# Kernel tuning notes

Measured on AMD Instinct MI355X. Metric: run time of the kernel, lower is better.

Reference implementation:

```python
"""Hybrid decoder trunk: DEPTH layers, each a single sandwich-normalised mixer sub-layer with four parallel head groups.

Each layer computes
  h = RMSNorm_pre(x) @ W_in                 (one combined input projection, columns partitioned among all groups + SiLU gate path)
  A: sliding-window (128) grouped-query softmax attention with per-head sinks, NoPE, banded 128-blocks
  B: short gated conv  y = B * conv3(C * x_in)  (causal depthwise width-3)
  C: multi-head latent attention (low-rank q / kv compression, decoupled rotary key), causal, 128-query blocks
  D: stick-breaking attention (sigmoid breaks, log-space cumulative sums, strictly causal, NoPE), 128-query blocks
  y = concat_g RMSNorm_g(out_g) * silu(gate)
  x <- x + RMSNorm_post(y @ W_out)
Inputs: x (BATCH, SEQ, D_MODEL) float32, positions (BATCH, SEQ) int32, per-layer stacked weights.
Output: (BATCH, SEQ, D_MODEL).
"""
import jax, jax.numpy as jnp
from jax import lax
import numpy as np

D_MODEL = 1024
BATCH = 2
SEQ = 8192
DEPTH = 2

BLOCK = 128
NORM_EPS = 1e-6
SWA_WINDOW = 128
SWA_HEADS = 4
SWA_KV_HEADS = 2
SWA_HEAD_DIM = 64
CONV_WIDTH = 256
CONV_K = 3
MLA_HEADS = 4
MLA_Q_RANK = 256
MLA_KV_RANK = 128
MLA_NOPE_DIM = 64
MLA_ROPE_DIM = 32
MLA_V_DIM = 64
ROPE_THETA = 10000.0
SB_HEADS = 4
SB_HEAD_DIM = 64
GROUP_WIDTH = 256
N_GROUPS = 4
D_MIX = GROUP_WIDTH * N_GROUPS

A_Q = SWA_HEADS * SWA_HEAD_DIM
A_KV = SWA_KV_HEADS * SWA_HEAD_DIM
SB_W = SB_HEADS * SB_HEAD_DIM
IN_SIZES = (A_Q, A_KV, A_KV,
            CONV_WIDTH, CONV_WIDTH, CONV_WIDTH,
            MLA_Q_RANK, MLA_KV_RANK, MLA_ROPE_DIM,
            SB_W, SB_W, SB_W,
            D_MIX)
D_IN = int(sum(IN_SIZES))
SPLIT_IDX = [int(v) for v in np.cumsum(IN_SIZES)[:-1]]


def rmsnorm(x, g):
    x32 = x.astype(jnp.float32)
    y = x32 * lax.rsqrt(jnp.mean(x32 * x32, axis=-1, keepdims=True) + NORM_EPS)
    return (y * g.astype(jnp.float32)).astype(x.dtype)


def to_blocks(t):
    b, s = t.shape[:2]
    t = t.reshape((b, s // BLOCK, BLOCK) + t.shape[2:])
    return jnp.moveaxis(t, 1, 0)


def from_blocks(t):
    t = jnp.moveaxis(t, 0, 1)
    return t.reshape((t.shape[0], t.shape[1] * t.shape[2]) + t.shape[3:])


def rope(x, pos):
    half = x.shape[-1] // 2
    freqs = ROPE_THETA ** (-jnp.arange(half, dtype=jnp.float32) / half)
    ang = pos.astype(jnp.float32)[..., None] * freqs
    ang = ang.reshape(ang.shape[:2] + (1,) * (x.ndim - 3) + (half,))
    cos, sin = jnp.cos(ang), jnp.sin(ang)
    x32 = x.astype(jnp.float32)
    x1, x2 = x32[..., :half], x32[..., half:]
    return jnp.concatenate([x1 * cos - x2 * sin, x1 * sin + x2 * cos], axis=-1).astype(x.dtype)


def swa_sink_attention(q, k, v, sinks):
    b, s, h, d = q.shape
    kvh = k.shape[2]
    g = h // kvh
    nb = s // BLOCK
    qb = q.reshape(b, nb, BLOCK, kvh, g, d).astype(jnp.float32)
    kb = k.reshape(b, nb, BLOCK, kvh, d).astype(jnp.float32)
    vb = v.reshape(b, nb, BLOCK, kvh, d).astype(jnp.float32)
    prev = lambda t: jnp.concatenate([jnp.zeros_like(t[:, :1]), t[:, :-1]], axis=1)
    kk = jnp.concatenate([prev(kb), kb], axis=2)
    vv = jnp.concatenate([prev(vb), vb], axis=2)
    scores = jnp.einsum('bnqhgd,bnkhd->bnhgqk', qb, kk) * (d ** -0.5)
    qi = jnp.arange(BLOCK)[:, None]
    kj = jnp.arange(2 * BLOCK)[None, :]
    diff = qi + BLOCK - kj
    blk = jnp.arange(nb)[:, None, None]
    valid = (diff >= 0) & (diff < SWA_WINDOW) & (blk * BLOCK + kj - BLOCK >= 0)
    scores = jnp.where(valid[None, :, None, None], scores, -jnp.inf)
    sink = jnp.broadcast_to(sinks.astype(jnp.float32).reshape(1, 1, kvh, g, 1, 1), scores.shape[:-1] + (1,))
    probs = jax.nn.softmax(jnp.concatenate([scores, sink], axis=-1), axis=-1)[..., :-1]
    out = jnp.einsum('bnhgqk,bnkhd->bnqhgd', probs, vv)
    return out.reshape(b, s, h * d).astype(q.dtype)


def short_gated_conv(bg, cg, xin, conv_w, conv_b):
    u = cg * xin
    y = lax.conv_general_dilated(u, conv_w[:, None, :], window_strides=(1,),
                                 padding=[(CONV_K - 1, 0)],
                                 dimension_numbers=('NWC', 'WIO', 'NWC'),
                                 feature_group_count=u.shape[-1])
    return bg * (y + conv_b)


def causal_softmax_attention(q, k, v):
    b, s, h, dk = q.shape
    scale = dk ** -0.5
    kf = k.astype(jnp.float32)
    vf = v.astype(jnp.float32)
    kpos = jnp.arange(s)

    def step(args):
        qblk, i = args
        sc = jnp.einsum('bqhd,bkhd->bhqk', qblk.astype(jnp.float32), kf) * scale
        qpos = i * BLOCK + jnp.arange(BLOCK)
        sc = jnp.where(kpos[None, :] <= qpos[:, None], sc, -jnp.inf)
        p = jax.nn.softmax(sc, axis=-1)
        return jnp.einsum('bhqk,bkhd->bqhd', p, vf)

    out = lax.map(step, (to_blocks(q), jnp.arange(s // BLOCK)))
    return from_blocks(out).reshape(b, s, -1).astype(q.dtype)


def mla(cq, ckv, kr, pos, g_q, w_uq, g_kv, w_ukv):
    b, s, _ = cq.shape
    q = (rmsnorm(cq, g_q) @ w_uq).reshape(b, s, MLA_HEADS, MLA_NOPE_DIM + MLA_ROPE_DIM)
    q = jnp.concatenate([q[..., :MLA_NOPE_DIM], rope(q[..., MLA_NOPE_DIM:], pos)], axis=-1)
    kv = (rmsnorm(ckv, g_kv) @ w_ukv).reshape(b, s, MLA_HEADS, MLA_NOPE_DIM + MLA_V_DIM)
    k_nope, v = kv[..., :MLA_NOPE_DIM], kv[..., MLA_NOPE_DIM:]
    k_rope = jnp.broadcast_to(rope(kr, pos)[:, :, None, :], (b, s, MLA_HEADS, MLA_ROPE_DIM))
    k = jnp.concatenate([k_nope, k_rope], axis=-1)
    return causal_softmax_attention(q, k, v)


def stick_breaking_attention(q, k, v):
    b, s, h, d = q.shape
    scale = d ** -0.5
    kf = k.astype(jnp.float32)
    vf = v.astype(jnp.float32)
    kpos = jnp.arange(s)

    def step(args):
        qblk, i = args
        z = jnp.einsum('bqhd,bkhd->bhqk', qblk.astype(jnp.float32), kf) * scale
        qpos = i * BLOCK + jnp.arange(BLOCK)
        mask = kpos[None, :] < qpos[:, None]
        log_keep = jnp.where(mask, jax.nn.log_sigmoid(-z), 0.0)
        after = lax.cumsum(log_keep, axis=3, reverse=True) - log_keep
        a = jnp.where(mask, jnp.exp(jax.nn.log_sigmoid(z) + after), 0.0)
        return jnp.einsum('bhqk,bkhd->bqhd', a, vf)

    out = lax.map(step, (to_blocks(q), jnp.arange(s // BLOCK)))
    return from_blocks(out).reshape(b, s, -1).astype(q.dtype)


def hybrid_layer(x, pos, g_pre, w_in, sinks, conv_w, conv_b, g_cq, w_uq, g_ckv, w_ukv, g_grp, w_out, g_post):
    b, s, _ = x.shape
    h = rmsnorm(x, g_pre) @ w_in
    (a_q, a_k, a_v, b_b, b_c, b_x, c_q, c_kv, c_kr, d_q, d_k, d_v, gate) = jnp.split(h, SPLIT_IDX, axis=-1)
    ya = swa_sink_attention(a_q.reshape(b, s, SWA_HEADS, SWA_HEAD_DIM),
                            a_k.reshape(b, s, SWA_KV_HEADS, SWA_HEAD_DIM),
                            a_v.reshape(b, s, SWA_KV_HEADS, SWA_HEAD_DIM), sinks)
    yb = short_gated_conv(b_b, b_c, b_x, conv_w, conv_b)
    yc = mla(c_q, c_kv, c_kr, pos, g_cq, w_uq, g_ckv, w_ukv)
    yd = stick_breaking_attention(d_q.reshape(b, s, SB_HEADS, SB_HEAD_DIM),
                                  d_k.reshape(b, s, SB_HEADS, SB_HEAD_DIM),
                                  d_v.reshape(b, s, SB_HEADS, SB_HEAD_DIM))
    y = jnp.stack([ya, yb, yc, yd], axis=2)
    y = rmsnorm(y, g_grp.reshape(N_GROUPS, GROUP_WIDTH)).reshape(b, s, D_MIX)
    y = y * jax.nn.silu(gate)
    return x + rmsnorm(y @ w_out, g_post)


def setup_inputs(seed: int = 0) -> dict:
    key = jax.random.key(seed)
    ks = jax.random.split(key, 16)
    f32 = jnp.float32
    nrm = lambda k, shape, scale: jax.random.normal(k, shape, f32) * scale
    gain = lambda k, shape: 1.0 + 0.02 * jax.random.normal(k, shape, f32)
    x = jax.random.normal(ks[0], (BATCH, SEQ, D_MODEL), f32)
    positions = jnp.broadcast_to(jnp.arange(SEQ, dtype=jnp.int32)[None, :], (BATCH, SEQ))
    return {
        "x": x,
        "positions": positions,
        "norm_pre": gain(ks[1], (DEPTH, D_MODEL)),
        "w_in": nrm(ks[2], (DEPTH, D_MODEL, D_IN), D_MODEL ** -0.5),
        "attn_sinks": nrm(ks[3], (DEPTH, SWA_HEADS), 0.5),
        "conv_w": nrm(ks[4], (DEPTH, CONV_K, CONV_WIDTH), CONV_K ** -0.5),
        "conv_b": nrm(ks[5], (DEPTH, CONV_WIDTH), 0.01),
        "mla_q_norm": gain(ks[6], (DEPTH, MLA_Q_RANK)),
        "mla_w_uq": nrm(ks[7], (DEPTH, MLA_Q_RANK, MLA_HEADS * (MLA_NOPE_DIM + MLA_ROPE_DIM)), MLA_Q_RANK ** -0.5),
        "mla_kv_norm": gain(ks[8], (DEPTH, MLA_KV_RANK)),
        "mla_w_ukv": nrm(ks[9], (DEPTH, MLA_KV_RANK, MLA_HEADS * (MLA_NOPE_DIM + MLA_V_DIM)), MLA_KV_RANK ** -0.5),
        "group_norm": gain(ks[10], (DEPTH, D_MIX)),
        "w_out": nrm(ks[11], (DEPTH, D_MIX, D_MODEL), D_MIX ** -0.5),
        "norm_post": gain(ks[12], (DEPTH, D_MODEL)),
    }


def reference(x, positions, norm_pre, w_in, attn_sinks, conv_w, conv_b, mla_q_norm, mla_w_uq,
              mla_kv_norm, mla_w_ukv, group_norm, w_out, norm_post):
    for l in range(DEPTH):
        x = hybrid_layer(x, positions, norm_pre[l], w_in[l], attn_sinks[l], conv_w[l], conv_b[l],
                         mla_q_norm[l], mla_w_uq[l], mla_kv_norm[l], mla_w_ukv[l],
                         group_norm[l], w_out[l], norm_post[l])
    return x
```

## Files before the change

### kernel.hip

```cpp
#include <hip/hip_runtime.h>
#include <hip/hip_cooperative_groups.h>
#include <cstdio>
#include <cstdint>
#include <cmath>
namespace pg8 {
#define PG8_LAS __attribute__((address_space(3)))
typedef unsigned short bf16_t;
typedef short bf16x8 __attribute__((ext_vector_type(8)));
typedef float f32x4 __attribute__((ext_vector_type(4)));
typedef unsigned u32x4 __attribute__((ext_vector_type(4)));
constexpr int BM = 256, BK = 64, HALF = 128, HTB = HALF * BK * 2  , STAGE_BYTES = 8 * HTB, NXCD = 8, WGM = 8;

__host__ __device__ __forceinline__ int lds_byte(int r, int c) { const int st = (r >> 4) * 2 + (c >> 5), rr = r & 15, cc = c & 31, ob = rr * 64 + cc * 2; return st * 1024 + (ob ^ (((ob >> 9) & 1) << 5)); }
__host__ __device__ __forceinline__ void stage_rc(int b, int& R, int& C) { const int st = b / 1024, sb = b % 1024, swz = sb ^ (((sb >> 9) & 1) << 5); R = (st >> 1) * 16 + swz / 64; C = (st & 1) * 32 + (swz % 64) / 2; }
__host__ __device__ __forceinline__ int perm32(int rho) { const int n = rho >> 4, i = rho & 15; return 8 * (i >> 2) + 4 * n + (i & 3); }

struct Unit { int pm, pn; };
struct Gemm { const bf16_t* A; const bf16_t* Bt; int M, N, K; };

struct StaticOrder {
    int nM, nN, nwg, G, c;
    __host__ __device__ void init(int M, int N, int G_, int c_) { nM = M / BM; nN = N / BM; nwg = nM * nN; G = G_; c = c_; }
    __host__ __device__ bool next(int i, Unit& u) const {
        const long L = (long)i * G + c; if (L >= nwg) return false;
// ... 166 lines not shown
#endif
#ifndef MK_REP_K
#define MK_REP_K -1
#endif
#ifndef MK_REP_N
#define MK_REP_N 1
#endif
namespace mk {
using pg8::bf16_t; using pg8::bf16x8; using pg8::f32x4; using pg8::u32x4;
typedef float f32x16 __attribute__((ext_vector_type(16)));
typedef unsigned u32x2 __attribute__((ext_vector_type(2)));
typedef float f32x2_t __attribute__((ext_vector_type(2)));
typedef __bf16 bf16x2_t __attribute__((ext_vector_type(2)));
#define LAS __attribute__((address_space(3)))
#define MFMA32(a, b, c) __builtin_amdgcn_mfma_f32_32x32x16_bf16((a), (b), (c), 0, 0, 0)

constexpr int M_TOK = 16384, SEQ = 8192, DM = 1024, DIN = 3488, DINP = 3584, NLAYER = 2;
constexpr int C_AQ = 0, C_AK = 256, C_AV = 384, C_BB = 512, C_BC = 768, C_BX = 1024, C_CQ = 1280, C_CKV = 1536, C_CKR = 1664,
              C_DQ = 1696, C_DK = 1952, C_DV = 2208, C_GATE = 2464;
constexpr float EPS = 1e-6f, LOG2E = 1.4426950408889634f;
constexpr float SC64 = 0.125f * LOG2E;
constexpr float QSC_MLA = 0.10206207261596575f * LOG2E;
constexpr int NWAVES = 8, NTHREADS = 512;
constexpr int LDS_BYTES = 122880 + 8 * 4096 + 1024;

constexpr size_t MiB = 1u << 20;
constexpr size_t WS_CTL = 0, CTL_BYTES = 65536;
constexpr int CW_BAR = 1024;
constexpr size_t WS_WIN = 1 * MiB;
constexpr size_t WS_WOUT = 15 * MiB;
constexpr size_t WS_WUQ = 19 * MiB;
constexpr size_t WS_WUKV = 19 * MiB + 512 * 1024;
constexpr size_t WS_XN = 32 * MiB;
constexpr size_t WS_H = 64 * MiB;
constexpr size_t WS_QC = 176 * MiB;
constexpr size_t WS_KC = 188 * MiB;
constexpr size_t WS_VTC = 200 * MiB;
constexpr size_t WS_VTA = 208 * MiB;
constexpr size_t WS_VTD = 212 * MiB;
constexpr size_t WS_Y = 220 * MiB;
constexpr size_t WS_END = 252 * MiB;

struct Params {
    const float* x; const int* pos; const float* norm_pre; const float* w_in; const float* sinks; const float* conv_w; const float* conv_b;
    const float* g_cq; const float* w_uq; const float* g_ckv; const float* w_ukv; const float* g_grp; const float* w_out; const float* g_post;
    float* out; unsigned char* ws; int ph_lo, ph_hi;
};

__device__ __forceinline__ unsigned pk2(float lo, float hi) { f32x2_t v = {lo, hi}; bf16x2_t b = __builtin_convertvector(v, bf16x2_t); return __builtin_bit_cast(unsigned, b); }
__device__ __forceinline__ float bf2f(short s) { return __uint_as_float(((unsigned)(unsigned short)s) << 16); }
__device__ __forceinline__ float bflo(unsigned u) { return __uint_as_float(u << 16); }
__device__ __forceinline__ float bfhi(unsigned u) { return __uint_as_float(u & 0xffff0000u); }
__device__ __forceinline__ bf16_t f2bf(float f) { return (bf16_t)(pk2(f, 0.f) & 0xffffu); }
__device__ __forceinline__ int crow(int i, int h) { return (i & 3) + 8 * (i >> 2) + 4 * h; }
__device__ __forceinline__ float ex2(float x) { return __builtin_amdgcn_exp2f(x); }
__device__ __forceinline__ float lg2(float x) { return __builtin_amdgcn_logf(x); }
__device__ __forceinline__ float wave_sum(float v) {
#pragma unroll
    for (int o = 1; o < 64; o <<= 1) v += __shfl_xor(v, o);
    return v;
}
__device__ __forceinline__ bf16x8 pack8(const float* e) {
    u32x4 w; w.x = pk2(e[0], e[1]); w.y = pk2(e[2], e[3]); w.z = pk2(e[4], e[5]); w.w = pk2(e[6], e[7]);
    return __builtin_bit_cast(bf16x8, w);
}

__device__ __forceinline__ void conv_wT(const float* __restrict__ W, int K, int N, int NP, const float* __restrict__ gain, bf16_t* __restrict__ dst,
                                        int a0, int a1, int b0, int b1, float sc, int gtid, int gthreads) {
    const int k8n = K / 8; const int items = NP * k8n;
#pragma unroll 2
    for (int it = gtid; it < items; it += gthreads) {
        const int n = it % NP, k8 = it / NP;
        u32x4 o = {0u, 0u, 0u, 0u};
        if (n < N) {
            const float cs = ((n >= a0 && n < a1) || (n >= b0 && n < b1)) ? sc : 1.f;
            float v[8];
#pragma unroll
            for (int j = 0; j < 8; ++j) v[j] = W[(size_t)(k8 * 8 + j) * N + n] * gain[k8 * 8 + j] * cs;
            o.x = pk2(v[0], v[1]); o.y = pk2(v[2], v[3]); o.z = pk2(v[4], v[5]); o.w = pk2(v[6], v[7]);
        }
        *(u32x4*)(dst + (size_t)n * K + k8 * 8) = o;
    }
}
__device__ __forceinline__ void rms_row_to_bf16(const float* __restrict__ xrow, bf16_t* __restrict__ orow, int lane) {
    f32x4 v[4]; float s = 0.f;
#pragma unroll
    for (int j = 0; j < 4; ++j) { v[j] = ((const f32x4*)xrow)[lane + 64 * j]; s += (v[j].x * v[j].x + v[j].y * v[j].y) + (v[j].z * v[j].z + v[j].w * v[j].w); }
    const float rs = rsqrtf(wave_sum(s) * (1.f / DM) + EPS);
#pragma unroll
    for (int j = 0; j < 4; ++j) { u32x2 o; o.x = pk2(v[j].x * rs, v[j].y * rs); o.y = pk2(v[j].z * rs, v[j].w * rs); ((u32x2*)orow)[lane + 64 * j] = o; }
}

__device__ __forceinline__ void rope_cs(int pos, int h, float (&cs)[8], float (&sn)[8]) {
#pragma unroll
    for (int i = 0; i < 8; ++i) {
        const int f = (i & 3) + 8 * (i >> 2) + 4 * h;
        const float freq = ex2(-(float)f * 0.830482023721841f);
        const float ang = (float)pos * freq;
        const double rev = (double)ang * 0.15915494309189535;
        const float fr = (float)(rev - __builtin_rint(rev));
        cs[i] = __builtin_amdgcn_cosf(fr); sn[i] = __builtin_amdgcn_sinf(fr);
    }
}
__device__ __forceinline__ void rope_apply(f32x16& a, const float (&cs)[8], const float (&sn)[8]) {
#pragma unroll
    for (int i = 0; i < 8; ++i) { const float x1 = a[i], x2 = a[i + 8]; a[i] = x1 * cs[i] - x2 * sn[i]; a[i + 8] = x1 * sn[i] + x2 * cs[i]; }
}
__device__ __forceinline__ void store_tile_rowmajor(bf16_t* dst  , const f32x16& a, int h) {
#pragma unroll
    for (int g = 0; g < 4; ++g) { u32x2 o; o.x = pk2(a[4 * g], a[4 * g + 1]); o.y = pk2(a[4 * g + 2], a[4 * g + 3]); *(u32x2*)(dst + 8 * g + 4 * h) = o; }
}
__device__ __forceinline__ void mq_unit(const bf16_t* __restrict__ H, const bf16_t* __restrict__ WT, const int* __restrict__ pos, bf16_t* __restrict__ QC, int tb, int hh, int lane) {
    const int r = lane & 31, h = lane >> 5, tok = tb * 32 + r;
    const bf16_t* src = H + (size_t)tok * DINP + C_CQ + 8 * h;
    bf16x8 bfr[16]; float ss = 0.f;
#pragma unroll
    for (int s = 0; s < 16; ++s) { bfr[s] = *(const bf16x8*)(src + 16 * s);
#pragma unroll
        for (int j = 0; j < 8; ++j) { const float v = bf2f(bfr[s][j]); ss += v * v; } }
    ss += __shfl_xor(ss, 32);
    const float rs = rsqrtf(ss * (1.f / 256.f) + EPS) * QSC_MLA;
    float cs[8], sn[8]; rope_cs(pos[tok], h, cs, sn);
    const bf16_t* W = WT + (size_t)(hh * 96 + r) * 256 + 8 * h;
#pragma unroll 1
    for (int nt = 0; nt < 3; ++nt) {
        f32x16 acc;
#pragma unroll
        for (int i = 0; i < 16; ++i) acc[i] = 0.f;
#pragma unroll
        for (int s = 0; s < 16; ++s) { const bf16x8 a = *(const bf16x8*)(W + (size_t)nt * 32 * 256 + 16 * s); acc = MFMA32(a, bfr[s], acc); }
#pragma unroll
        for (int i = 0; i < 16; ++i) acc[i] *= rs;
        if (nt == 2) rope_apply(acc, cs, sn);
        store_tile_rowmajor(QC + (size_t)tok * 384 + hh * 96 + nt * 32, acc, h);
    }
}
__device__ __forceinline__ void vt_flush(LAS bf16_t* stg, bf16_t* __restrict__ dst  , int lane) {
    const LAS u32x4* rp = (const LAS u32x4*)(stg + lane * 32);
    u32x4 w[4];
#pragma unroll
    for (int c = 0; c < 4; ++c) w[c] = rp[c];
    u32x4* gp = (u32x4*)(dst + (size_t)lane * SEQ);
#pragma unroll
    for (int c = 0; c < 4; ++c) gp[c] = w[c];
}
__device__ __forceinline__ void mkv_unit(const bf16_t* __restrict__ H, const bf16_t* __restrict__ WT, const int* __restrict__ pos, bf16_t* __restrict__ KC, bf16_t* __restrict__ VTC, int tb, int hh, int lane, LAS bf16_t* stg) {
    const int r = lane & 31, h = lane >> 5, tok = tb * 32 + r;
    const bf16_t* src = H + (size_t)tok * DINP + C_CKV + 8 * h;
    bf16x8 bfr[8]; float ss = 0.f;
#pragma unroll
    for (int s = 0; s < 8; ++s) { bfr[s] = *(const bf16x8*)(src + 16 * s);
#pragma unroll
        for (int j = 0; j < 8; ++j) { const float v = bf2f(bfr[s][j]); ss += v * v; } }
    ss += __shfl_xor(ss, 32);
    const float rs = rsqrtf(ss * (1.f / 128.f) + EPS);
    const bf16_t* W = WT + (size_t)(hh * 128 + r) * 128 + 8 * h;
    const int b = (tb * 32) / SEQ, t0 = (tb * 32) % SEQ;
#pragma unroll 1
    for (int nt = 0; nt < 4; ++nt) {
        f32x16 acc;
#pragma unroll
        for (int i = 0; i < 16; ++i) acc[i] = 0.f;
#pragma unroll
        for (int s = 0; s < 8; ++s) { const bf16x8 a = *(const bf16x8*)(W + (size_t)nt * 32 * 128 + 16 * s); acc = MFMA32(a, bfr[s], acc); }
#pragma unroll
        for (int i = 0; i < 16; ++i) acc[i] *= rs;
        if (nt < 2) store_tile_rowmajor(KC + (size_t)tok * 384 + hh * 96 + nt * 32, acc, h);
        else {
            LAS bf16_t* sp = stg + ((nt - 2) * 32 + 4 * h) * 32 + r;
#pragma unroll
            for (int i = 0; i < 16; ++i) sp[((i & 3) + 8 * (i >> 2)) * 32] = f2bf(acc[i]);
        }
    }
    vt_flush(stg, VTC + ((size_t)((b * 4 + hh) * 64)) * SEQ + t0, lane);
    f32x16 kr;
    const bf16_t* krp = H + (size_t)tok * DINP + C_CKR + 4 * h;
#pragma unroll
    for (int g = 0; g < 4; ++g) { const u32x2 w = *(const u32x2*)(krp + 8 * g); kr[4 * g] = bflo(w.x); kr[4 * g + 1] = bfhi(w.x); kr[4 * g + 2] = bflo(w.y); kr[4 * g + 3] = bfhi(w.y); }
    float cs[8], sn[8]; rope_cs(pos[tok], h, cs, sn);
    rope_apply(kr, cs, sn);
    store_tile_rowmajor(KC + (size_t)tok * 384 + hh * 96 + 64, kr, h);
}
__device__ __forceinline__ void vt_unit(const bf16_t* __restrict__ H, int col0, int NH, bf16_t* __restrict__ VT, int tb, int head, int lane, LAS bf16_t* stg) {
    const int r = lane & 31, h = lane >> 5, tok = tb * 32 + r, b = (tb * 32) / SEQ, t0 = (tb * 32) % SEQ;
    const bf16_t* src = H + (size_t)tok * DINP + col0 + head * 64 + 32 * h;
    bf16x8 v[4];
#pragma unroll
    for (int c = 0; c < 4; ++c) v[c] = *(const bf16x8*)(src + 8 * c);
    LAS bf16_t* sp = stg + (32 * h) * 32 + r;
#pragma unroll
    for (int c = 0; c < 4; ++c)
#pragma unroll
        for (int j = 0; j < 8; ++j) sp[(8 * c + j) * 32] = (bf16_t)v[c][j];
    vt_flush(stg, VT + ((size_t)((b * NH + head) * 64)) * SEQ + t0, lane);
}
__device__ __forceinline__ void conv_unit(const bf16_t* __restrict__ H, const float* __restrict__ cw, const float* __restrict__ cb, bf16_t* __restrict__ Y, int tb8, int lane) {
    const int tok0 = tb8 * 8, t0 = tok0 % SEQ, ch = 4 * lane;
    const f32x4 w0 = *(const f32x4*)(cw + ch), w1 = *(const f32x4*)(cw + 256 + ch), w2 = *(const f32x4*)(cw + 512 + ch), bs = *(const f32x4*)(cb + ch);
    u32x2 cc[10], xx[10], bb[8];
    const int back = (t0 >= 2) ? 2 : 0;
#pragma unroll
    for (int i = 0; i < 10; ++i) { const int ti = (i < 2) ? (i - back) : (i - 2); const bf16_t* p = H + (size_t)(tok0 + ti) * DINP + ch;
        cc[i] = *(const u32x2*)(p + C_BC); xx[i] = *(const u32x2*)(p + C_BX); if (i >= 2) bb[i - 2] = *(const u32x2*)(p + C_BB); }
    f32x4 u[10];
#pragma unroll
    for (int i = 0; i < 10; ++i) u[i] = (f32x4){bflo(cc[i].x) * bflo(xx[i].x), bfhi(cc[i].x) * bfhi(xx[i].x), bflo(cc[i].y) * bflo(xx[i].y), bfhi(cc[i].y) * bfhi(xx[i].y)};
    if (back == 0) { u[0] = (f32x4){0.f, 0.f, 0.f, 0.f}; u[1] = (f32x4){0.f, 0.f, 0.f, 0.f}; }
#pragma unroll
    for (int i = 0; i < 8; ++i) {
        const f32x4 bg = {bflo(bb[i].x), bfhi(bb[i].x), bflo(bb[i].y), bfhi(bb[i].y)};
        const f32x4 y = bg * (w0 * u[i] + w1 * u[i + 1] + w2 * u[i + 2] + bs);
        u32x2 o; o.x = pk2(y.x, y.y); o.y = pk2(y.z, y.w);
        *(u32x2*)(Y + (size_t)(tok0 + i) * DM + 256 + ch) = o;
    }
}

__device__ __forceinline__ void o_flush(LAS bf16_t* stg, bf16_t* __restrict__ Orow0, int opitch, int lane) {
    u32x4 w[4];
#pragma unroll
    for (int j = 0; j < 4; ++j) w[j] = *(const LAS u32x4*)(stg + (lane + 64 * j) * 8);
#pragma unroll
    for (int j = 0; j < 4; ++j) { const int c = lane + 64 * j; *(u32x4*)(Orow0 + (size_t)(c >> 3) * opitch + (c & 7) * 8) = w[j]; }
}
template <int DKS, bool SINK>
__device__ __forceinline__ void softmax_unit(const bf16_t* __restrict__ Qrow0, int qpitch, const bf16_t* __restrict__ Kb, int kpitch, const bf16_t* __restrict__ VT,
                                             int qb, int kt_begin, int window, float sink2, bf16_t* __restrict__ Orow0, int opitch, int lane, LAS bf16_t* stg) {
    const int r = lane & 31, h = lane >> 5;
    const int pr = (r & ~12) | ((r & 8) >> 1) | ((r & 4) << 1);
    bf16x8 qf[DKS];
#pragma unroll
    for (int s = 0; s < DKS; ++s) qf[s] = *(const bf16x8*)(Qrow0 + (size_t)r * qpitch + 16 * s + 8 * h);
    f32x16 o0, o1;
#pragma unroll
    for (int i = 0; i < 16; ++i) { o0[i] = 0.f; o1[i] = 0.f; }
    float m = -1e30f, l = 0.f;
    const int kt_end = qb + 1, q = 32 * qb + r;
    const bf16_t* kp = Kb + (size_t)(32 * kt_begin + pr) * kpitch + 8 * h;
    const bf16_t* vp = VT + (size_t)r * SEQ + 32 * kt_begin + 8 * h;
    bf16x8 kf[DKS];
#pragma unroll
    for (int s = 0; s < DKS; ++s) kf[s] = *(const bf16x8*)(kp + 16 * s);
    for (int kt = kt_begin; kt < kt_end; ++kt) {
        bf16x8 kn[DKS];
        if (kt + 1 < kt_end) {
#pragma unroll
            for (int s = 0; s < DKS; ++s) kn[s] = *(const bf16x8*)(kp + (size_t)32 * kpitch + 16 * s);
        } else {
// ... 352 lines not shown
#define XB_XGEN(j)  (2304 + 64 * (j))
#define XB_TOP      3328
#define XB_TOPGEN   3392
#define XCD_BAR_WORDS 3456
#define XB_SPIN_CAP (1u << 18)

__device__ __forceinline__ unsigned xb_ld(unsigned* p)              { return __hip_atomic_load(p, __ATOMIC_RELAXED, __HIP_MEMORY_SCOPE_AGENT); }
__device__ __forceinline__ unsigned xb_add(unsigned* p, unsigned v) { return __hip_atomic_fetch_add(p, v, __ATOMIC_RELAXED, __HIP_MEMORY_SCOPE_AGENT); }
__device__ __forceinline__ unsigned xb_xcc_id() { return (unsigned)__builtin_amdgcn_s_getreg((3 << 11) | 20) & 0xFu; }
#define XB_SPIN(cond, bar) do { unsigned _sp = 0; while (cond) { __builtin_amdgcn_s_sleep(1); \
    if ((++_sp & 255u) == 0u) { if (xb_ld(&(bar)[XB_TMO])) break; if (_sp > XB_SPIN_CAP) { atomicAdd(&(bar)[XB_TMO], 1u); break; } } } } while (0)

struct XcdBarrier {
    unsigned* bar; unsigned x;
    volatile LAS unsigned* st;
};

__device__ __forceinline__ XcdBarrier xcd_barrier_post(unsigned* bar, volatile LAS unsigned* st) {
    XcdBarrier b; b.bar = bar; b.x = xb_xcc_id(); b.st = st;
    if (threadIdx.x == 0) (void)xb_add(&bar[XB_XCNT(b.x)], 1u);
    return b;
}
__device__ __forceinline__ void xcd_barrier_complete(unsigned* bar, unsigned x, unsigned& nloc, unsigned& nx) {
    const unsigned G = gridDim.x * gridDim.y * gridDim.z;
    unsigned sum, cnt, mine, sp = 0u;
    for (;;) {
        sum = 0u; cnt = 0u; mine = 0u;
#pragma unroll
        for (unsigned j = 0; j < 16; ++j) { const unsigned c = xb_ld(&bar[XB_XCNT(j)]); sum += c; cnt += (c > 0u) ? 1u : 0u; mine = (j == x) ? c : mine; }
        if (sum == G) break;
        __builtin_amdgcn_s_sleep(1);
        if ((++sp & 255u) == 0u) { if (xb_ld(&bar[XB_TMO])) break; if (sp > XB_SPIN_CAP) { atomicAdd(&bar[XB_TMO], 1u); break; } }
    }
    nloc = mine > 0u ? mine : 1u; nx = cnt > 0u ? cnt : 1u;
}

__device__ __forceinline__ void xcd_barrier(const XcdBarrier& b) {
    asm volatile("s_waitcnt vmcnt(0)" ::: "memory");
    __syncthreads();
    if (threadIdx.x == 0) {
        unsigned* bar = b.bar;
        __builtin_amdgcn_s_waitcnt(0);
        unsigned nloc = b.st[0], nx = b.st[1];
        if (nloc == 0u) { xcd_barrier_complete(bar, b.x, nloc, nx); b.st[0] = nloc; b.st[1] = nx; }
        const unsigned old = xb_add(&bar[XB_XSUB(b.x)], 1u);
        const unsigned gen = old / nloc;
        if (old + 1u == (gen + 1u) * nloc) {
            __builtin_amdgcn_fence(__ATOMIC_RELEASE, "agent");
            asm volatile("s_waitcnt vmcnt(0)" ::: "memory");
            const unsigned og = xb_add(&bar[XB_TOP], 1u);
            const unsigned tg = og / nx;
            if (og + 1u == (tg + 1u) * nx) xb_add(&bar[XB_TOPGEN], 1u);
            else XB_SPIN(xb_ld(&bar[XB_TOPGEN]) == tg, bar);
            __builtin_amdgcn_fence(__ATOMIC_ACQUIRE, "agent");
            xb_add(&bar[XB_XGEN(b.x)], 1u);
            asm volatile("s_waitcnt vmcnt(0)" ::: "memory");
        } else {
            XB_SPIN(xb_ld(&bar[XB_XGEN(b.x)]) == gen, bar);
            __builtin_amdgcn_fence(__ATOMIC_ACQUIRE, "agent");
            asm volatile("s_waitcnt vmcnt(0)" ::: "memory");
        }
    }
    __syncthreads();
}

__global__ void __launch_bounds__(NTHREADS, 2) fwd(Params P) {
    extern __shared__ __attribute__((aligned(16))) unsigned char lds_raw[];
    LAS unsigned char* lds = (LAS unsigned char*)lds_raw;
    constexpr int G = 256, NGW = G * NWAVES, gthreads = G * NTHREADS;
    const int bx = blockIdx.x;
#if MK_COOP
    cooperative_groups::grid_group grid = cooperative_groups::this_grid();
    volatile LAS unsigned* MISC = (volatile LAS unsigned*)(lds + MISC_OFF);
    if (threadIdx.x < 64) MISC[threadIdx.x] = 0u;
    __syncthreads();
    XcdBarrier bar = xcd_barrier_post((unsigned*)(P.ws + WS_CTL) + CW_BAR, MISC + 8);
#endif
    for (int ph = P.ph_lo; ph < P.ph_hi; ++ph) {
        const int nrep = ((ph >= 1 && ph <= 6 && ((ph - 1) == MK_REP_K || (MK_REP_K == 6 && ph == 3))) || (ph == 0 && MK_REP_K == 7)) ? MK_REP_N : 1;
        for (int rep = 0; rep < nrep; ++rep) {
        int tid_o = threadIdx.x; asm volatile("" : "+v"(tid_o));
        const int tid = tid_o, lane = tid & 63, wave = __builtin_amdgcn_readfirstlane(tid >> 6);
        const int gw = bx * NWAVES + wave, gtid = bx * NTHREADS + tid;
        LAS bf16_t* stg = (LAS bf16_t*)(lds + wave * 4096);
        unsigned char* ws = P.ws; asm volatile("" : "+s"(ws));
        unsigned* ctl = (unsigned*)(ws + WS_CTL);
        bf16_t* XN = (bf16_t*)(ws + WS_XN); bf16_t* H = (bf16_t*)(ws + WS_H);
        bf16_t* QC = (bf16_t*)(ws + WS_QC); bf16_t* KC = (bf16_t*)(ws + WS_KC);
        bf16_t* VTC = (bf16_t*)(ws + WS_VTC); bf16_t* VTA = (bf16_t*)(ws + WS_VTA); bf16_t* VTD = (bf16_t*)(ws + WS_VTD);
        bf16_t* Y = (bf16_t*)(ws + WS_Y);
        if (ph == 0) {
            for (int l = 0; l < NLAYER; ++l) {
                conv_wT(P.w_in + (size_t)l * DM * DIN, DM, DIN, DINP, P.norm_pre + l * DM, (bf16_t*)(ws + WS_WIN) + (size_t)l * DINP * DM, C_AQ, C_AQ + 256, C_DQ, C_DQ + 256, SC64, gtid, gthreads);
                conv_wT(P.w_out + (size_t)l * DM * DM, DM, DM, DM, P.g_grp + l * DM, (bf16_t*)(ws + WS_WOUT) + (size_t)l * DM * DM, 0, 0, 0, 0, 1.f, gtid, gthreads);
                conv_wT(P.w_uq + (size_t)l * 256 * 384, 256, 384, 384, P.g_cq + l * 256, (bf16_t*)(ws + WS_WUQ + (size_t)l * 262144), 0, 0, 0, 0, 1.f, gtid, gthreads);
                conv_wT(P.w_ukv + (size_t)l * 128 * 512, 128, 512, 512, P.g_ckv + l * 128, (bf16_t*)(ws + WS_WUKV + (size_t)l * 131072), 0, 0, 0, 0, 1.f, gtid, gthreads);
            }
            { const float* __restrict__ xr = P.x; bf16_t* __restrict__ xo = XN;
#pragma unroll 2
              for (int mrow = gw; mrow < M_TOK; mrow += NGW) rms_row_to_bf16(xr + (size_t)mrow * DM, xo + (size_t)mrow * DM, lane); }
        } else {
            const int l = (ph - 1) / 6, k = (ph - 1) % 6;
            if (k == 0 || k == 4) {
                if (k == 0) {
                    pg8::Gemm g{XN, (const bf16_t*)(ws + WS_WIN) + (size_t)l * DINP * DM, M_TOK, DINP, DM}; pg8::StaticOrder S; S.init(M_TOK, DINP, G, bx);
                    pg8::EpiBf16<0> E{H, DINP, nullptr, 0, 0, 1.f};
                    pg8::gemm_phase<pg8::EpiBf16<0>, pg8::StaticOrder, true, true>(lds, g, S, E);
                } else {
                    pg8::Gemm g{XN, (const bf16_t*)(ws + WS_WOUT) + (size_t)l * DM * DM, M_TOK, DM, DM}; pg8::StaticOrder S; S.init(M_TOK, DM, G, bx);
                    pg8::EpiBf16<0> E{Y, DM, nullptr, 0, 0, 1.f};
                    pg8::gemm_phase<pg8::EpiBf16<0>, pg8::StaticOrder, true, true>(lds, g, S, E);
                }
            } else if (k == 1) {
                const bf16_t* WUQ = (const bf16_t*)(ws + WS_WUQ + (size_t)l * 262144);
                const bf16_t* WUKV = (const bf16_t*)(ws + WS_WUKV + (size_t)l * 131072);
                constexpr int NTB = M_TOK / 32;
                constexpr int U_MQ = NTB * 4, U_MKV = NTB * 4, U_VTA = NTB * 2, U_VTD = NTB * 4, U_CONV = M_TOK / 8;
                constexpr int U_ALL = U_MQ + U_MKV + U_VTA + U_VTD + U_CONV;
                for (int u = gw; u < U_ALL; u += NGW) {
                    int v = u;
                    if (v < U_MQ) { mq_unit(H, WUQ, P.pos, QC, v >> 2, v & 3, lane); continue; } v -= U_MQ;
                    if (v < U_MKV) { mkv_unit(H, WUKV, P.pos, KC, VTC, v >> 2, v & 3, lane, stg); continue; } v -= U_MKV;
                    if (v < U_VTA) { vt_unit(H, C_AV, 2, VTA, v >> 1, v & 1, lane, stg); continue; } v -= U_VTA;
                    if (v < U_VTD) { vt_unit(H, C_DV, 4, VTD, v >> 2, v & 3, lane, stg); continue; } v -= U_VTD;
                    conv_unit(H, P.conv_w + l * 768, P.conv_b + l * 256, Y, v, lane);
                }
            } else if (k == 2) {
                if (rep == 0 || MK_REP_K == 2)
                for (int pu = bx; pu < 256; pu += G) {
                    const int bh = pu & 7, Gq = pu >> 3;
                    mla_unit_blk(QC, KC, VTC, Y, bh, 63 - Gq, lds, tid);
                    mla_unit_blk(QC, KC, VTC, Y, bh, Gq, lds, tid);
                }
                if (rep == 0 || MK_REP_K == 6) {
                    const int bh = bx & 7, G8 = bx >> 3, b = bh >> 2, hh = bh & 3, qb = 8 * G8 + wave;
                    const size_t row0 = (size_t)b * SEQ + 32 * qb;
                    LAS bf16_t* ostg = (LAS bf16_t*)(lds + STG_OFF + wave * 4096);
                    {
                        const int kvh = hh >> 1;
                        const bf16_t* Kb = H + (size_t)b * SEQ * DINP + C_AK + kvh * 64;
                        const bf16_t* VT = VTA + (size_t)(b * 2 + kvh) * 64 * SEQ;
                        stage_kv64<SWA_NK, SWA_VP>(Kb, DINP, VT, 256 * G8 - 128, lds, tid);
                        __syncthreads();
                        swa_wave_lds(H + row0 * DINP + C_AQ + hh * 64, DINP, lds, qb, 8 * G8 - 4, P.sinks[l * 4 + hh] * LOG2E, Y + row0 * DM + hh * 64, DM, lane, ostg);
                        __syncthreads();
                    }
                    {
                        const bf16_t* Kb = H + (size_t)b * SEQ * DINP + C_DK + hh * 64;
                        const bf16_t* VT = VTD + (size_t)(b * 4 + hh) * 64 * SEQ;
                        stage_kv64<SB_NK, SB_VP>(Kb, DINP, VT, 256 * G8 - 192, lds, tid);
                        __syncthreads();
                        sb_wave_lds(H + row0 * DINP + C_DQ + hh * 64, DINP, lds, Kb, DINP, VT, qb, 8 * G8 - 6, Y + row0 * DM + 768 + hh * 64, DM, lane, ostg);
                        __syncthreads();
                    }
                }
            } else if (k == 3) {
                const bf16_t* __restrict__ Yr = Y; const bf16_t* __restrict__ Hr = H; bf16_t* __restrict__ XNw = XN;
#pragma unroll 2
                for (int mrow = gw; mrow < M_TOK; mrow += NGW) {
                    const u32x4* yp = (const u32x4*)(Yr + (size_t)mrow * DM) + 2 * lane;
                    const u32x4* gp = (const u32x4*)(Hr + (size_t)mrow * DINP + C_GATE) + 2 * lane;
                    const u32x4 y0 = yp[0], y1 = yp[1], g0 = gp[0], g1 = gp[1];
                    float yv[16], gv[16];
#pragma unroll
                    for (int j = 0; j < 4; ++j) { yv[2 * j] = bflo(y0[j]); yv[2 * j + 1] = bfhi(y0[j]); yv[8 + 2 * j] = bflo(y1[j]); yv[8 + 2 * j + 1] = bfhi(y1[j]);
                                                  gv[2 * j] = bflo(g0[j]); gv[2 * j + 1] = bfhi(g0[j]); gv[8 + 2 * j] = bflo(g1[j]); gv[8 + 2 * j + 1] = bfhi(g1[j]); }
                    float ss = 0.f;
#pragma unroll
                    for (int j = 0; j < 16; ++j) ss += yv[j] * yv[j];
                    ss += __shfl_xor(ss, 1); ss += __shfl_xor(ss, 2); ss += __shfl_xor(ss, 4); ss += __shfl_xor(ss, 8);
                    const float rs = rsqrtf(ss * (1.f / 256.f) + EPS);
                    float o[16];
#pragma unroll
                    for (int j = 0; j < 16; ++j) { const float gg = gv[j]; o[j] = yv[j] * rs * gg * __builtin_amdgcn_rcpf(1.f + ex2(-gg * LOG2E)); }
                    u32x4 w0, w1;
#pragma unroll
                    for (int j = 0; j < 4; ++j) { w0[j] = pk2(o[2 * j], o[2 * j + 1]); w1[j] = pk2(o[8 + 2 * j], o[8 + 2 * j + 1]); }
                    u32x4* op = (u32x4*)(XNw + (size_t)mrow * DM) + 2 * lane;
                    op[0] = w0; op[1] = w1;
                }
            } else {
                const float* base = (l == 0) ? P.x : P.out;
                const float* gpost = P.g_post + l * DM;
                for (int mrow0 = gw; mrow0 < M_TOK; mrow0 += 2 * NGW) {
                    f32x4 zz[2][4], xv[2][4]; float s1[2] = {0.f, 0.f}, s2[2] = {0.f, 0.f};
                    const bool two = (mrow0 + NGW < M_TOK);
#pragma unroll
                    for (int rr = 0; rr < 2; ++rr) { const int mrow = (rr == 0 || two) ? mrow0 + rr * NGW : mrow0;
#pragma unroll
                        for (int j = 0; j < 4; ++j) { const u32x2 w = ((const u32x2*)(Y + (size_t)mrow * DM))[lane + 64 * j]; zz[rr][j] = (f32x4){bflo(w.x), bfhi(w.x), bflo(w.y), bfhi(w.y)};
                            xv[rr][j] = ((const f32x4*)(base + (size_t)mrow * DM))[lane + 64 * j]; } }
                    f32x4 gpv[4];
#pragma unroll
                    for (int j = 0; j < 4; ++j) gpv[j] = ((const f32x4*)gpost)[lane + 64 * j];
#pragma unroll
                    for (int rr = 0; rr < 2; ++rr)
#pragma unroll
                        for (int j = 0; j < 4; ++j) s1[rr] += (zz[rr][j].x * zz[rr][j].x + zz[rr][j].y * zz[rr][j].y) + (zz[rr][j].z * zz[rr][j].z + zz[rr][j].w * zz[rr][j].w);
                    const float rz0 = rsqrtf(wave_sum(s1[0]) * (1.f / DM) + EPS), rz1 = rsqrtf(wave_sum(s1[1]) * (1.f / DM) + EPS);
#pragma unroll
                    for (int rr = 0; rr < 2; ++rr) { const float rz = rr ? rz1 : rz0;
#pragma unroll
                        for (int j = 0; j < 4; ++j) { xv[rr][j] = xv[rr][j] + zz[rr][j] * rz * gpv[j];
                            s2[rr] += (xv[rr][j].x * xv[rr][j].x + xv[rr][j].y * xv[rr][j].y) + (xv[rr][j].z * xv[rr][j].z + xv[rr][j].w * xv[rr][j].w); } }
#pragma unroll
// ... 55 lines not shown
```

Baseline: 929.4 us.

## Stage MLA up-projection weights in LDS and tile weight transposes

In the MLA projection phase, each workgroup now loads the per-head W_uq and W_ukv slices into padded LDS once, and its waves read MFMA operands from there instead of re-reading them from global memory per unit. Work mapping is fixed so each block handles one head and eight token blocks; the other units keep the grid-stride loop. The one-time weight transpose/convert phase is rewritten to go through a padded LDS scratch tile so global reads and writes are coalesced, with explicit zero-fill of the padded rows. The cost is more LDS use, a barrier, and a fixed block-to-work mapping that assumes the grid size matches.

New measurement: 890.2 us. 4.2% less time.

```diff
diff --git a/kernel.hip b/kernel.hip
--- a/kernel.hip
+++ b/kernel.hip
@@ -272,6 +272,22 @@
         *(u32x4*)(dst + (size_t)n * K + k8 * 8) = o;
     }
 }
+__device__ __forceinline__ void wT_item(const float* __restrict__ W, int K, int N, const float* __restrict__ gain, bf16_t* __restrict__ WT, int a0, int a1, int b0, int b1, float sc,
+                                        LAS float* scr, int item, int lane) {
+    const int nblk = N / 32, kb = item / nblk, nb = item - kb * nblk, k0 = 64 * kb, n0 = 32 * nb;
+#pragma unroll 8
+    for (int i = 0; i < 32; ++i) { const int kk = 2 * i + (lane >> 5); scr[kk * 33 + (lane & 31)] = W[(size_t)(k0 + kk) * N + n0 + (lane & 31)]; }
+    const int c = lane & 7;
+    float g8[8];
+#pragma unroll
+    for (int j = 0; j < 8; ++j) g8[j] = gain[k0 + 8 * c + j];
+#pragma unroll
+    for (int j = 0; j < 4; ++j) { const int n = (lane >> 3) + 8 * j, nn = n0 + n; const LAS float* sp = scr + (8 * c) * 33 + n;
+        const float cs = ((nn >= a0 && nn < a1) || (nn >= b0 && nn < b1)) ? sc : 1.f;
+        u32x4 o; o.x = pk2(sp[0 * 33] * g8[0] * cs, sp[1 * 33] * g8[1] * cs); o.y = pk2(sp[2 * 33] * g8[2] * cs, sp[3 * 33] * g8[3] * cs);
+        o.z = pk2(sp[4 * 33] * g8[4] * cs, sp[5 * 33] * g8[5] * cs); o.w = pk2(sp[6 * 33] * g8[6] * cs, sp[7 * 33] * g8[7] * cs);
+        *(u32x4*)(WT + (size_t)nn * K + k0 + 8 * c) = o; }
+}
 __device__ __forceinline__ void rms_row_to_bf16(const float* __restrict__ xrow, bf16_t* __restrict__ orow, int lane) {
     f32x4 v[4]; float s = 0.f;
 #pragma unroll
@@ -300,7 +316,8 @@
 #pragma unroll
     for (int g = 0; g < 4; ++g) { u32x2 o; o.x = pk2(a[4 * g], a[4 * g + 1]); o.y = pk2(a[4 * g + 2], a[4 * g + 3]); *(u32x2*)(dst + 8 * g + 4 * h) = o; }
 }
-__device__ __forceinline__ void mq_unit(const bf16_t* __restrict__ H, const bf16_t* __restrict__ WT, const int* __restrict__ pos, bf16_t* __restrict__ QC, int tb, int hh, int lane) {
+constexpr int WQP = 528, WKP = 272, WQ_BYTES = 96 * WQP;
+__device__ __forceinline__ void mq_unit(const bf16_t* __restrict__ H, const LAS unsigned char* Wl, const int* __restrict__ pos, bf16_t* __restrict__ QC, int tb, int hh, int lane) {
     const int r = lane & 31, h = lane >> 5, tok = tb * 32 + r;
     const bf16_t* src = H + (size_t)tok * DINP + C_CQ + 8 * h;
     bf16x8 bfr[16]; float ss = 0.f;
@@ -311,14 +328,14 @@
     ss += __shfl_xor(ss, 32);
     const float rs = rsqrtf(ss * (1.f / 256.f) + EPS) * QSC_MLA;
     float cs[8], sn[8]; rope_cs(pos[tok], h, cs, sn);
-    const bf16_t* W = WT + (size_t)(hh * 96 + r) * 256 + 8 * h;
+    const LAS unsigned char* W = Wl + r * WQP + 16 * h;
 #pragma unroll 1
     for (int nt = 0; nt < 3; ++nt) {
         f32x16 acc;
 #pragma unroll
         for (int i = 0; i < 16; ++i) acc[i] = 0.f;
 #pragma unroll
-        for (int s = 0; s < 16; ++s) { const bf16x8 a = *(const bf16x8*)(W + (size_t)nt * 32 * 256 + 16 * s); acc = MFMA32(a, bfr[s], acc); }
+        for (int s = 0; s < 16; ++s) { const bf16x8 a = *(const LAS bf16x8*)(W + nt * 32 * WQP + 32 * s); acc = MFMA32(a, bfr[s], acc); }
 #pragma unroll
         for (int i = 0; i < 16; ++i) acc[i] *= rs;
         if (nt == 2) rope_apply(acc, cs, sn);
@@ -334,7 +351,7 @@
 #pragma unroll
     for (int c = 0; c < 4; ++c) gp[c] = w[c];
 }
-__device__ __forceinline__ void mkv_unit(const bf16_t* __restrict__ H, const bf16_t* __restrict__ WT, const int* __restrict__ pos, bf16_t* __restrict__ KC, bf16_t* __restrict__ VTC, int tb, int hh, int lane, LAS bf16_t* stg) {
+__device__ __forceinline__ void mkv_unit(const bf16_t* __restrict__ H, const LAS unsigned char* Wl, const int* __restrict__ pos, bf16_t* __restrict__ KC, bf16_t* __restrict__ VTC, int tb, int hh, int lane, LAS bf16_t* stg) {
     const int r = lane & 31, h = lane >> 5, tok = tb * 32 + r;
     const bf16_t* src = H + (size_t)tok * DINP + C_CKV + 8 * h;
     bf16x8 bfr[8]; float ss = 0.f;
@@ -344,7 +361,7 @@
         for (int j = 0; j < 8; ++j) { const float v = bf2f(bfr[s][j]); ss += v * v; } }
     ss += __shfl_xor(ss, 32);
     const float rs = rsqrtf(ss * (1.f / 128.f) + EPS);
-    const bf16_t* W = WT + (size_t)(hh * 128 + r) * 128 + 8 * h;
+    const LAS unsigned char* W = Wl + r * WKP + 16 * h;
     const int b = (tb * 32) / SEQ, t0 = (tb * 32) % SEQ;
 #pragma unroll 1
     for (int nt = 0; nt < 4; ++nt) {
@@ -352,7 +369,7 @@
 #pragma unroll
         for (int i = 0; i < 16; ++i) acc[i] = 0.f;
 #pragma unroll
-        for (int s = 0; s < 8; ++s) { const bf16x8 a = *(const bf16x8*)(W + (size_t)nt * 32 * 128 + 16 * s); acc = MFMA32(a, bfr[s], acc); }
+        for (int s = 0; s < 8; ++s) { const bf16x8 a = *(const LAS bf16x8*)(W + nt * 32 * WKP + 32 * s); acc = MFMA32(a, bfr[s], acc); }
 #pragma unroll
         for (int i = 0; i < 16; ++i) acc[i] *= rs;
         if (nt < 2) store_tile_rowmajor(KC + (size_t)tok * 384 + hh * 96 + nt * 32, acc, h);
@@ -871,7 +888,7 @@
         int tid_o = threadIdx.x; asm volatile("" : "+v"(tid_o));
         const int tid = tid_o, lane = tid & 63, wave = __builtin_amdgcn_readfirstlane(tid >> 6);
         const int gw = bx * NWAVES + wave, gtid = bx * NTHREADS + tid;
-        LAS bf16_t* stg = (LAS bf16_t*)(lds + wave * 4096);
+        LAS bf16_t* stg = (LAS bf16_t*)(lds + 122880 + wave * 4096);
         unsigned char* ws = P.ws; asm volatile("" : "+s"(ws));
         unsigned* ctl = (unsigned*)(ws + WS_CTL);
         bf16_t* XN = (bf16_t*)(ws + WS_XN); bf16_t* H = (bf16_t*)(ws + WS_H);
@@ -879,11 +896,18 @@
         bf16_t* VTC = (bf16_t*)(ws + WS_VTC); bf16_t* VTA = (bf16_t*)(ws + WS_VTA); bf16_t* VTD = (bf16_t*)(ws + WS_VTD);
         bf16_t* Y = (bf16_t*)(ws + WS_Y);
         if (ph == 0) {
-            for (int l = 0; l < NLAYER; ++l) {
-                conv_wT(P.w_in + (size_t)l * DM * DIN, DM, DIN, DINP, P.norm_pre + l * DM, (bf16_t*)(ws + WS_WIN) + (size_t)l * DINP * DM, C_AQ, C_AQ + 256, C_DQ, C_DQ + 256, SC64, gtid, gthreads);
-                conv_wT(P.w_out + (size_t)l * DM * DM, DM, DM, DM, P.g_grp + l * DM, (bf16_t*)(ws + WS_WOUT) + (size_t)l * DM * DM, 0, 0, 0, 0, 1.f, gtid, gthreads);
-                conv_wT(P.w_uq + (size_t)l * 256 * 384, 256, 384, 384, P.g_cq + l * 256, (bf16_t*)(ws + WS_WUQ + (size_t)l * 262144), 0, 0, 0, 0, 1.f, gtid, gthreads);
-                conv_wT(P.w_ukv + (size_t)l * 128 * 512, 128, 512, 512, P.g_ckv + l * 128, (bf16_t*)(ws + WS_WUKV + (size_t)l * 131072), 0, 0, 0, 0, 1.f, gtid, gthreads);
+            {
+                LAS float* scr = (LAS float*)(lds + wave * 16384);
+                constexpr int I_IN = (DM / 64) * (DIN / 32), I_OUT = (DM / 64) * (DM / 32), I_UQ = (256 / 64) * (384 / 32), I_UKV = (128 / 64) * (512 / 32), I_L = I_IN + I_OUT + I_UQ + I_UKV;
+                for (int it = gw; it < NLAYER * I_L; it += NGW) {
+                    const int l = it / I_L; int v = it - l * I_L;
+                    if (v < I_IN) { wT_item(P.w_in + (size_t)l * DM * DIN, DM, DIN, P.norm_pre + l * DM, (bf16_t*)(ws + WS_WIN) + (size_t)l * DINP * DM, C_AQ, C_AQ + 256, C_DQ, C_DQ + 256, SC64, scr, v, lane); continue; } v -= I_IN;
+                    if (v < I_OUT) { wT_item(P.w_out + (size_t)l * DM * DM, DM, DM, P.g_grp + l * DM, (bf16_t*)(ws + WS_WOUT) + (size_t)l * DM * DM, 0, 0, 0, 0, 1.f, scr, v, lane); continue; } v -= I_OUT;
+                    if (v < I_UQ) { wT_item(P.w_uq + (size_t)l * 256 * 384, 256, 384, P.g_cq + l * 256, (bf16_t*)(ws + WS_WUQ + (size_t)l * 262144), 0, 0, 0, 0, 1.f, scr, v, lane); continue; } v -= I_UQ;
+                    wT_item(P.w_ukv + (size_t)l * 128 * 512, 128, 512, P.g_ckv + l * 128, (bf16_t*)(ws + WS_WUKV + (size_t)l * 131072), 0, 0, 0, 0, 1.f, scr, v, lane);
+                }
+                for (int it = gtid; it < NLAYER * (DINP - DIN) * (DM / 8); it += gthreads) { const int l = it / ((DINP - DIN) * (DM / 8)), v = it - l * ((DINP - DIN) * (DM / 8));
+                    *(u32x4*)((bf16_t*)(ws + WS_WIN) + (size_t)l * DINP * DM + (size_t)DIN * DM + (size_t)v * 8) = (u32x4){0u, 0u, 0u, 0u}; }
             }
             { const float* __restrict__ xr = P.x; bf16_t* __restrict__ xo = XN;
 #pragma unroll 2
@@ -903,13 +927,27 @@
             } else if (k == 1) {
                 const bf16_t* WUQ = (const bf16_t*)(ws + WS_WUQ + (size_t)l * 262144);
                 const bf16_t* WUKV = (const bf16_t*)(ws + WS_WUKV + (size_t)l * 131072);
+                {
+                    const int hh = bx & 3, tg = bx >> 2;
+                    u32x4 wq[6], wk[4];
+#pragma unroll
+                    for (int i = 0; i < 6; ++i) { const int c = tid + 512 * i, row = c >> 5, cc = c & 31; wq[i] = *(const u32x4*)(WUQ + (size_t)(hh * 96 + row) * 256 + 8 * cc); }
+#pragma unroll
+                    for (int i = 0; i < 4; ++i) { const int c = tid + 512 * i, row = c >> 4, cc = c & 15; wk[i] = *(const u32x4*)(WUKV + (size_t)(hh * 128 + row) * 128 + 8 * cc); }
+#pragma unroll
+                    for (int i = 0; i < 6; ++i) { const int c = tid + 512 * i, row = c >> 5, cc = c & 31; *(LAS u32x4*)(lds + row * WQP + 16 * cc) = wq[i]; }
+#pragma unroll
+                    for (int i = 0; i < 4; ++i) { const int c = tid + 512 * i, row = c >> 4, cc = c & 15; *(LAS u32x4*)(lds + WQ_BYTES + row * WKP + 16 * cc) = wk[i]; }
+                    __syncthreads();
+                    const int tb = 8 * tg + wave;
+                    mq_unit(H, lds, P.pos, QC, tb, hh, lane);
+                    mkv_unit(H, lds + WQ_BYTES, P.pos, KC, VTC, tb, hh, lane, stg);
+                }
                 constexpr int NTB = M_TOK / 32;
-                constexpr int U_MQ = NTB * 4, U_MKV = NTB * 4, U_VTA = NTB * 2, U_VTD = NTB * 4, U_CONV = M_TOK / 8;
-                constexpr int U_ALL = U_MQ + U_MKV + U_VTA + U_VTD + U_CONV;
+                constexpr int U_VTA = NTB * 2, U_VTD = NTB * 4, U_CONV = M_TOK / 8;
+                constexpr int U_ALL = U_VTA + U_VTD + U_CONV;
                 for (int u = gw; u < U_ALL; u += NGW) {
                     int v = u;
-                    if (v < U_MQ) { mq_unit(H, WUQ, P.pos, QC, v >> 2, v & 3, lane); continue; } v -= U_MQ;
-                    if (v < U_MKV) { mkv_unit(H, WUKV, P.pos, KC, VTC, v >> 2, v & 3, lane, stg); continue; } v -= U_MKV;
                     if (v < U_VTA) { vt_unit(H, C_AV, 2, VTA, v >> 1, v & 1, lane, stg); continue; } v -= U_VTA;
                     if (v < U_VTD) { vt_unit(H, C_DV, 4, VTD, v >> 2, v & 3, lane, stg); continue; } v -= U_VTD;
                     conv_unit(H, P.conv_w + l * 768, P.conv_b + l * 256, Y, v, lane);
```
